# Performance work log

Measured on AMD Instinct MI355X. Metric: run time of the kernel, lower is better.

Reference implementation:

```python
import math
import jax, jax.numpy as jnp
from jax import lax

D_MODEL = 1024
BATCH = 8
SEQ = 8192
DEPTH = 2

CTX_LEN = 256
GRID_W = 64
QBLOCK = 128
WINDOW = 128
ROPE_THETA = 10000.0
EPS = 1e-6
NEG_INF = -1e30
D_FF = 2816
N_SUBLAYERS = 3
N_BRANCH = 4

HEAD_DIM = 64
GQA_HEADS = 4
GQA_KV_HEADS = 2
MLA_HEADS = 4
MLA_Q_RANK = 256
MLA_KV_RANK = 128
MLA_NOPE = 64
MLA_ROPE = 32
MLA_V = 64
DIFF_HEADS = 4
DIFF_QK = 32
DIFF_V = 2 * DIFF_QK
SWA_HEADS = 4
SWA_KV_HEADS = 2
BRANCH_W = 256

GQA_COLS = (GQA_HEADS + 2 * GQA_KV_HEADS) * HEAD_DIM
MLA_COLS = MLA_Q_RANK + MLA_KV_RANK + MLA_ROPE
DIFF_COLS = DIFF_HEADS * (4 * DIFF_QK + DIFF_V)
SWA_COLS = (SWA_HEADS + 2 * SWA_KV_HEADS) * HEAD_DIM
GATE_COLS = N_BRANCH * D_MODEL
IN_SPLITS = [GQA_COLS, GQA_COLS + MLA_COLS, GQA_COLS + MLA_COLS + DIFF_COLS,
             GQA_COLS + MLA_COLS + DIFF_COLS + SWA_COLS]
IN_COLS = IN_SPLITS[-1] + GATE_COLS

GQA_SCALE = HEAD_DIM ** -0.5
MLA_SCALE = (MLA_NOPE + MLA_ROPE) ** -0.5
DIFF_SCALE = DIFF_QK ** -0.5


def rms_norm(x, g):
    xf = x.astype(jnp.float32)
    y = xf * lax.rsqrt(jnp.mean(xf * xf, axis=-1, keepdims=True) + EPS)
    return (y * g.astype(jnp.float32)).astype(x.dtype)


def adaln(x, g, shift, scale):
    return rms_norm(x, g) * (1 + scale[:, None, :]) + shift[:, None, :]


def swiglu(x, w_gate, w_up, w_down):
    return (jax.nn.silu(x @ w_gate) * (x @ w_up)) @ w_down


def ffn_half(x, mod_s, g_pre, g_post, w_gate, w_up, w_down):
    u = adaln(x, g_pre, mod_s[:, 0], mod_s[:, 1])
    return x + 0.5 * mod_s[:, 2][:, None, :] * rms_norm(swiglu(u, w_gate, w_up, w_down), g_post)


def axial_rope_tables(n_tokens, rot_dim):
    rows = n_tokens // GRID_W
    row = jnp.repeat(jnp.arange(rows, dtype=jnp.float32), GRID_W)
    col = jnp.tile(jnp.arange(GRID_W, dtype=jnp.float32), rows)
    half = rot_dim // 2
    inv_freq = ROPE_THETA ** (-jnp.arange(0, half, 2, dtype=jnp.float32) / half)
    ang_r = row[:, None] * inv_freq[None, :]
    ang_c = col[:, None] * inv_freq[None, :]
    return (jnp.cos(ang_r), jnp.sin(ang_r), jnp.cos(ang_c), jnp.sin(ang_c))


def _rotate(x, cos, sin):
    n = x.shape[-1] // 2
    x1, x2 = x[..., :n], x[..., n:]
    cos, sin = cos[:, None, :], sin[:, None, :]
    return jnp.concatenate([x1 * cos - x2 * sin, x2 * cos + x1 * sin], axis=-1)


def apply_axial_rope(x, rope):
    if rope is None:
        return x
    cos_r, sin_r, cos_c, sin_c = rope
    h = x.shape[-1] // 2
    out = jnp.concatenate([_rotate(x[..., :h], cos_r, sin_r), _rotate(x[..., h:], cos_c, sin_c)], axis=-1)
    return out.astype(x.dtype)


def q_heads(q, n_kv):
    B, T, H, d = q.shape
    return q.reshape(B, T, n_kv, H // n_kv, d).transpose(0, 2, 3, 1, 4)


def kv_heads(k):
    return k.transpose(0, 2, 1, 3)


def merge_heads(o):
    B, K, G, T, d = o.shape
    return o.transpose(0, 3, 1, 2, 4).reshape(B, T, K * G * d)


def gqa_proj(h, n_heads, n_kv, rope, q_gain=None, k_gain=None):
    B, T, _ = h.shape
    q, k, v = jnp.split(h, [n_heads * HEAD_DIM, (n_heads + n_kv) * HEAD_DIM], axis=-1)
    q = q.reshape(B, T, n_heads, HEAD_DIM)
    k = k.reshape(B, T, n_kv, HEAD_DIM)
    v = v.reshape(B, T, n_kv, HEAD_DIM)
    if q_gain is not None:
        q = rms_norm(q, q_gain)
        k = rms_norm(k, k_gain)
    q = apply_axial_rope(q, rope)
    k = apply_axial_rope(k, rope)
    return q_heads(q, n_kv), kv_heads(k), kv_heads(v)


def mla_proj(h, q_gain, kv_gain, w_uq, w_ukv, rope):
    B, T, _ = h.shape
    c_q, c_kv, k_pe = jnp.split(h, [MLA_Q_RANK, MLA_Q_RANK + MLA_KV_RANK], axis=-1)
    q = (rms_norm(c_q, q_gain) @ w_uq).reshape(B, T, MLA_HEADS, MLA_NOPE + MLA_ROPE)
    kv = (rms_norm(c_kv, kv_gain) @ w_ukv).reshape(B, T, MLA_HEADS, MLA_NOPE + MLA_V)
    q_nope, q_pe = q[..., :MLA_NOPE], q[..., MLA_NOPE:]
    k_nope, v = kv[..., :MLA_NOPE], kv[..., MLA_NOPE:]
    q_pe = apply_axial_rope(q_pe, rope)
    k_pe = apply_axial_rope(k_pe[:, :, None, :], rope)
    q = jnp.concatenate([q_nope, q_pe], axis=-1)
    k = jnp.concatenate([k_nope, jnp.broadcast_to(k_pe, (B, T, MLA_HEADS, MLA_ROPE))], axis=-1)
    return q_heads(q, MLA_HEADS), kv_heads(k), kv_heads(v)


def diff_proj(h, rope):
    B, T, _ = h.shape
    q, k, v = jnp.split(h, [2 * DIFF_HEADS * DIFF_QK, 4 * DIFF_HEADS * DIFF_QK], axis=-1)
    q = apply_axial_rope(q.reshape(B, T, 2 * DIFF_HEADS, DIFF_QK), rope).reshape(B, T, DIFF_HEADS, 2, DIFF_QK)
    k = apply_axial_rope(k.reshape(B, T, 2 * DIFF_HEADS, DIFF_QK), rope).reshape(B, T, DIFF_HEADS, 2, DIFF_QK)
    v = v.reshape(B, T, DIFF_HEADS, DIFF_V)
    return (q_heads(q[..., 0, :], DIFF_HEADS), q_heads(q[..., 1, :], DIFF_HEADS),
            kv_heads(k[..., 0, :]), kv_heads(k[..., 1, :]), kv_heads(v))


def sweep_query_blocks(block_fn, *qs):
    S = qs[0].shape[-2]
    nb = S // QBLOCK

    def split(a):
        return jnp.moveaxis(a.reshape(a.shape[:-2] + (nb, QBLOCK, a.shape[-1])), -3, 0)

    out = lax.map(lambda xs: block_fn(xs[0], *xs[1]), (jnp.arange(nb), tuple(split(a) for a in qs)))
    out = jnp.moveaxis(out, 0, -3)
    return out.reshape(out.shape[:-3] + (S, out.shape[-1]))


def _scores(q, k, scale):
    return jnp.einsum('bkgqd,bktd->bkgqt', q, k, preferred_element_type=jnp.float32) * scale


def _weigh(p, v):
    return jnp.einsum('bkgqt,bktd->bkgqd', p.astype(v.dtype), v)


def _sink_column(sink, s):
    return jnp.broadcast_to(sink.astype(jnp.float32)[None, :, :, None, None], s.shape[:-1] + (1,))


def dense_attention(q, k, v, scale, sink=None):
    def block(b, qb):
        s = _scores(qb, k, scale)
        if sink is None:
            return _weigh(jax.nn.softmax(s, axis=-1), v)
        p = jax.nn.softmax(jnp.concatenate([s, _sink_column(sink, s)], axis=-1), axis=-1)[..., :-1]
        return _weigh(p, v)
    return sweep_query_blocks(block, q)


def diff_attention(q1, q2, k1, k2, v, lam, scale):
    def block(b, q1b, q2b):
        p = (jax.nn.softmax(_scores(q1b, k1, scale), axis=-1)
             - lam * jax.nn.softmax(_scores(q2b, k2, scale), axis=-1))
        return _weigh(p, v)
    return sweep_query_blocks(block, q1, q2)


def window_attention(q, k, v, k_ctx, v_ctx, sink, scale):
    S = q.shape[-2]
    pad = ((0, 0), (0, 0), (QBLOCK, QBLOCK), (0, 0))
    k_pad, v_pad = jnp.pad(k, pad), jnp.pad(v, pad)
    qi = jnp.arange(QBLOCK)[:, None]
    kj = jnp.arange(3 * QBLOCK)[None, :]
    band = jnp.abs(kj - qi - QBLOCK) <= WINDOW

    def block(b, qb):
        kb = lax.dynamic_slice_in_dim(k_pad, b * QBLOCK, 3 * QBLOCK, axis=2)
        vb = lax.dynamic_slice_in_dim(v_pad, b * QBLOCK, 3 * QBLOCK, axis=2)
        j = (b - 1) * QBLOCK + kj
        allowed = band & (j >= 0) & (j < S)
        s_lat = jnp.where(allowed, _scores(qb, kb, scale), NEG_INF)
        s_ctx = _scores(qb, k_ctx, scale)
        s = jnp.concatenate([s_ctx, s_lat, _sink_column(sink, s_lat)], axis=-1)
        p = jax.nn.softmax(s, axis=-1)[..., :-1]
        return _weigh(p, jnp.concatenate([v_ctx, vb], axis=2))
    return sweep_query_blocks(block, q)


def diff_finish(o, gain, lam_init):
    return merge_heads(rms_norm(o, gain) * (1 - lam_init))


def diff_lambda_init(layer):
    return 0.8 - 0.6 * math.exp(-0.3 * layer)


def merge_branches(h_gate, outs, w_branch, w_out):
    g = jax.nn.sigmoid(h_gate.reshape(h_gate.shape[:-1] + (N_BRANCH, D_MODEL)))
    y = g[..., 0, :] * (outs[0] @ w_branch[0])
    for i in range(1, N_BRANCH):
        y = y + g[..., i, :] * (outs[i] @ w_branch[i])
    return y @ w_out


def token_mixers(u, u_c, w_in, gqa_q_norm, gqa_k_norm, mla_q_norm, mla_kv_norm, mla_w_uq, mla_w_ukv,
                 diff_lambda, diff_subln, swa_sink, w_branch, w_out, lam_init, ropes, need_ctx):
    h = jnp.split(u @ w_in, IN_SPLITS, axis=-1)
    hc = jnp.split(u_c @ w_in, IN_SPLITS, axis=-1)
    sink = swa_sink.reshape(SWA_KV_HEADS, SWA_HEADS // SWA_KV_HEADS)
    lf = diff_lambda.astype(jnp.float32)
    lam = jnp.exp(jnp.sum(lf[0] * lf[1])) - jnp.exp(jnp.sum(lf[2] * lf[3])) + lam_init

    def cat(a_ctx, a_lat):
        return jnp.concatenate([a_ctx, a_lat], axis=2)

    qa, ka, va = gqa_proj(h[0], GQA_HEADS, GQA_KV_HEADS, ropes[HEAD_DIM], gqa_q_norm, gqa_k_norm)
    qa_c, ka_c, va_c = gqa_proj(hc[0], GQA_HEADS, GQA_KV_HEADS, None, gqa_q_norm, gqa_k_norm)
    qm, km, vm = mla_proj(h[1], mla_q_norm, mla_kv_norm, mla_w_uq, mla_w_ukv, ropes[MLA_ROPE])
    qm_c, km_c, vm_c = mla_proj(hc[1], mla_q_norm, mla_kv_norm, mla_w_uq, mla_w_ukv, None)
    q1, q2, k1, k2, vd = diff_proj(h[2], ropes[DIFF_QK])
    q1_c, q2_c, k1_c, k2_c, vd_c = diff_proj(hc[2], None)
    qs, ks, vs = gqa_proj(h[3], SWA_HEADS, SWA_KV_HEADS, ropes[HEAD_DIM])
    qs_c, ks_c, vs_c = gqa_proj(hc[3], SWA_HEADS, SWA_KV_HEADS, None)

    outs = [merge_heads(dense_attention(qa, cat(ka_c, ka), cat(va_c, va), GQA_SCALE)),
            merge_heads(dense_attention(qm, cat(km_c, km), cat(vm_c, vm), MLA_SCALE)),
            diff_finish(diff_attention(q1, q2, cat(k1_c, k1), cat(k2_c, k2), cat(vd_c, vd), lam, DIFF_SCALE),
                        diff_subln, lam_init),
            merge_heads(window_attention(qs, ks, vs, ks_c, vs_c, sink, GQA_SCALE))]
    y = merge_branches(h[4], outs, w_branch, w_out)
    if not need_ctx:
        return y, None
    outs_c = [merge_heads(dense_attention(qa_c, ka_c, va_c, GQA_SCALE)),
              merge_heads(dense_attention(qm_c, km_c, vm_c, MLA_SCALE)),
              diff_finish(diff_attention(q1_c, q2_c, k1_c, k2_c, vd_c, lam, DIFF_SCALE), diff_subln, lam_init),
              merge_heads(dense_attention(qs_c, ks_c, vs_c, GQA_SCALE, sink))]
    return y, merge_branches(hc[4], outs_c, w_branch, w_out)

# ... rest of the reference not shown
```

## Files before the change

kernel.hip:

```cpp
#include <hip/hip_runtime.h>
#include <hip/hip_cooperative_groups.h>
#include <cstdio>
#include <cstdint>
namespace cg = cooperative_groups;

#define LAS __attribute__((address_space(3)))
typedef unsigned short bf16_t;
typedef short bf16x8 __attribute__((ext_vector_type(8)));
typedef short s16x4 __attribute__((ext_vector_type(4)));
typedef float f32x4 __attribute__((ext_vector_type(4)));
typedef float f32x16 __attribute__((ext_vector_type(16)));
typedef unsigned u32x4 __attribute__((ext_vector_type(4)));
typedef unsigned u32x2 __attribute__((ext_vector_type(2)));

constexpr int DM = 1024, NB = 8, SEQ = 8192, CTX = 256, RPB = SEQ + CTX, R = NB * RPB, DFF = 2816;
constexpr int NHIN = 2304, INCOLS = 6304, GATE0 = 2208;
constexpr int MODW = 9216;
constexpr float EPS = 1e-6f;
constexpr float LOG2E = 1.4426950408889634f;
constexpr float QS_GQA = 0.125f * LOG2E, QS_MLA = 0.10206207261596577f * LOG2E, QS_DIFF = 0.17677669529663687f * LOG2E;

constexpr size_t MiB = 1u << 20;
constexpr size_t WS_MOD = 0;
constexpr size_t WS_XC = 2 * MiB;
// ... 71 lines not shown
#pragma unroll
            for (int ai = 0; ai < 2; ++ai)
#pragma unroll
                for (int m = 0; m < 4; ++m) { bf16_t* rowp = O + (size_t)(row0 + ai * HALF + m * 16) * ldc + col0;
#pragma unroll
                    for (int bj = 0; bj < 2; ++bj) { const f32x4 v0 = acc[ai][bj][m][0], v1 = acc[ai][bj][m][1];
                        u32x4 w; w.x = cvt_pk_bf16(v0[0], v0[1]); w.y = cvt_pk_bf16(v0[2], v0[3]); w.z = cvt_pk_bf16(v1[0], v1[1]); w.w = cvt_pk_bf16(v1[2], v1[3]);
                        *(u32x4*)(rowp + bj * HALF) = w; } }
        } else if (mode == 1) {
            const int col0 = u.pn * HALF + wc * 32 + 8 * fq;
#pragma unroll
            for (int ai = 0; ai < 2; ++ai)
#pragma unroll
                for (int m = 0; m < 4; ++m) { bf16_t* rowp = O + (size_t)(row0 + ai * HALF + m * 16) * ldc + col0;
                    float h[8];
#pragma unroll
                    for (int n = 0; n < 2; ++n)
#pragma unroll
                        for (int e = 0; e < 4; ++e) { const float g = acc[ai][0][m][n][e], up = acc[ai][1][m][n][e]; h[n * 4 + e] = g * sigmoidf_(g) * up; }
                    u32x4 w; w.x = cvt_pk_bf16(h[0], h[1]); w.y = cvt_pk_bf16(h[2], h[3]); w.z = cvt_pk_bf16(h[4], h[5]); w.w = cvt_pk_bf16(h[6], h[7]);
                    *(u32x4*)rowp = w; }
        } else if (mode == 3) {
            const int col0 = u.pn * BM + wc * 32 + 8 * fq;
#pragma unroll
            for (int ai = 0; ai < 2; ++ai)
#pragma unroll
                for (int m = 0; m < 4; ++m) { bf16_t* rowp = O + (size_t)(row0 + ai * HALF + m * 16) * ldc + col0;
#pragma unroll
                    for (int bj = 0; bj < 2; ++bj) { const f32x4 v0 = acc[ai][bj][m][0], v1 = acc[ai][bj][m][1];
                        u32x4 w; w.x = cvt_pk_bf16(sigmoidf_(v0[0]), sigmoidf_(v0[1])); w.y = cvt_pk_bf16(sigmoidf_(v0[2]), sigmoidf_(v0[3]));
                        w.z = cvt_pk_bf16(sigmoidf_(v1[0]), sigmoidf_(v1[1])); w.w = cvt_pk_bf16(sigmoidf_(v1[2]), sigmoidf_(v1[3]));
                        *(u32x4*)(rowp + bj * HALF) = w; } }
        } else {
            const int gcol0 = u.pn * BM + wc * 32 + 8 * fq, col0 = u.pn * 64 + wc * 16 + 4 * fq;
#pragma unroll
            for (int ai = 0; ai < 2; ++ai)
#pragma unroll
                for (int m = 0; m < 4; ++m) { float y0 = 0.f, y1 = 0.f, y2 = 0.f, y3 = 0.f;
                    const bf16_t* gp = (const bf16_t*)scr + (size_t)(row0 + ai * HALF + m * 16) * 4096 + gcol0;
#pragma unroll
                    for (int bj = 0; bj < 2; ++bj) { const u32x4 w = *(const u32x4*)(gp + bj * HALF); const f32x4 v0 = acc[ai][bj][m][0], v1 = acc[ai][bj][m][1];
                        y0 += bflo(w.x) * v0[0] + bflo(w.z) * v1[0]; y1 += bfhi(w.x) * v0[1] + bfhi(w.z) * v1[1];
                        y2 += bflo(w.y) * v0[2] + bflo(w.w) * v1[2]; y3 += bfhi(w.y) * v0[3] + bfhi(w.w) * v1[3]; }
                    u32x2 o; o.x = cvt_pk_bf16(y0, y1); o.y = cvt_pk_bf16(y2, y3);
                    *(u32x2*)(O + (size_t)(row0 + ai * HALF + m * 16) * ldc + col0) = o; }
        }
    }
};

template <bool ZSKIP, class Sched>
__device__ __forceinline__ void gemm_phase(LAS unsigned char* lds, const Gemm g, const Sched& S, const Epi& E) {
    const int tid = ptid(), wid = __builtin_amdgcn_readfirstlane(tid >> 6), lane = tid & 63, wr = wid >> 2, wc = wid & 3, fr = lane & 15, fq = lane >> 4;
    const int K = g.K, nt = K / BK;
    unsigned voffA[2], voffB[2];
#pragma unroll
    for (int i = 0; i < 2; ++i) { int Rr, C; stage_rc(tid * 16 + i * 8192, Rr, C); const int Rb = (Rr & ~31) + perm32(Rr & 31);
        voffA[i] = (unsigned)(Rr * g.lda + C) * 2u; voffB[i] = (unsigned)(Rb * g.ldb + C) * 2u; }
    const size_t kstep = (size_t)(BK * 2);
    const size_t hsA = (size_t)HALF * g.lda * 2, hsB = (size_t)HALF * g.ldb * 2;
    const size_t tsA = 2 * hsA, tsB = 2 * hsB;
    const unsigned ldsw = (unsigned)wid * 1024u;
    const int aoff = lds_byte(wr * 64 + fr, fq * 8), boff = lds_byte(wc * 32 + fr, fq * 8);
#define PG8_SA(b, h) (((b) * 2 + (h)) * HTB)
#define PG8_SB(b, h) ((4 + (b) * 2 + (h)) * HTB)
#define PG8_STAGE(bufoff, gbase, voff) do { _Pragma("unroll") for (int _i = 0; _i < 2; ++_i) \
        __builtin_amdgcn_global_load_lds((const unsigned*)((const char*)(gbase) + (voff)[_i]), (LAS unsigned*)(lds + (bufoff) + ldsw + _i * 8192), 16, 0, 0); } while (0)
#define PG8_LDA(dst, b, h) do { _Pragma("unroll") for (int m = 0; m < 4; ++m) _Pragma("unroll") for (int k = 0; k < 2; ++k) dst[m][k] = *(const LAS bf16x8*)(lds + PG8_SA(b, h) + aoff + m * 2048 + k * 1024); } while (0)
#define PG8_LDB(dst, b, h) do { _Pragma("unroll") for (int n = 0; n < 2; ++n) _Pragma("unroll") for (int k = 0; k < 2; ++k) dst[n][k] = *(const LAS bf16x8*)(lds + PG8_SB(b, h) + boff + n * 2048 + k * 1024); } while (0)
#define PG8_MMA(ai, bj, At, Bt) do { __builtin_amdgcn_s_setprio(1); _Pragma("unroll") for (int m = 0; m < 4; ++m) _Pragma("unroll") for (int n = 0; n < 2; ++n) _Pragma("unroll") for (int k = 0; k < 2; ++k) \
        acc[ai][bj][m][n] = __builtin_amdgcn_mfma_f32_16x16x32_bf16(Bt[n][k], At[m][k], acc[ai][bj][m][n], 0, 0, 0); __builtin_amdgcn_s_setprio(0); } while (0)
#define PG8_MMA1(ai, bj, nn, At, Bt) do { __builtin_amdgcn_s_setprio(1); _Pragma("unroll") for (int m = 0; m < 4; ++m) _Pragma("unroll") for (int k = 0; k < 2; ++k) \
        acc[ai][bj][m][nn] = __builtin_amdgcn_mfma_f32_16x16x32_bf16(Bt[nn][k], At[m][k], acc[ai][bj][m][nn], 0, 0, 0); __builtin_amdgcn_s_setprio(0); } while (0)
#define PG8_MMAZ(ai, At) do { if (zbr == 0) PG8_MMA1(ai, 0, 0, At, B0); else if (zbr == 1) PG8_MMA1(ai, 0, 1, At, B0); else if (zbr == 2) PG8_MMA1(ai, 1, 0, At, B1); else PG8_MMA1(ai, 1, 1, At, B1); } while (0)
#define PG8_MM2(ai, At) do { if constexpr (ZSKIP) PG8_MMAZ(ai, At); else { PG8_MMA(ai, 0, At, B0); PG8_MMA(ai, 1, At, B1); } } while (0)
#define PG8_WAIT_V(n) asm volatile("s_waitcnt vmcnt(" #n ")" ::: "memory")
#define PG8_WAIT_L(n) asm volatile("s_waitcnt lgkmcnt(" #n ")" ::: "memory")
#define PG8_BAR __builtin_amdgcn_s_barrier()
#define PG8_SCHED __builtin_amdgcn_sched_barrier(0)
#define PG8_UA(u) ((const char*)((u).kind ? g.A2 : g.A) + (size_t)(u).pm * tsA)
#define PG8_UB(u) ((const char*)((u).kind ? g.Bt2 : g.Bt) + (size_t)(u).pn * tsB)
    Unit cur, nxt; int ui = 0;
    if (!S.next(0, cur)) return;
    f32x4 acc[2][2][4][2];
#pragma unroll
    for (int a = 0; a < 2; ++a)
#pragma unroll
        for (int b = 0; b < 2; ++b)
#pragma unroll
            for (int m = 0; m < 4; ++m)
#pragma unroll
                for (int n = 0; n < 2; ++n) acc[a][b][m][n] = (f32x4){0.f, 0.f, 0.f, 0.f};
    bf16x8 At[4][2], B0[2][2], B1[2][2];
    const char* cA = PG8_UA(cur); const char* cB = PG8_UB(cur);
    {
        PG8_STAGE(PG8_SB(0, 0), cB, voffB); PG8_STAGE(PG8_SB(0, 1), cB + hsB, voffB); PG8_STAGE(PG8_SA(0, 0), cA, voffA); PG8_STAGE(PG8_SA(0, 1), cA + hsA, voffA);
        if (wr == 1) PG8_BAR;
        PG8_WAIT_V(2); PG8_BAR;
        PG8_STAGE(PG8_SB(1, 0), cB + kstep, voffB); PG8_STAGE(PG8_SA(1, 0), cA + kstep, voffA); PG8_STAGE(PG8_SB(1, 1), cB + hsB + kstep, voffB);
        PG8_WAIT_V(6); PG8_BAR;
    }
    for (;;) {
        const bool has_next = S.next(ui + 1, nxt);
        const char* nA = has_next ? PG8_UA(nxt) : cA; const char* nB = has_next ? PG8_UB(nxt) : cB;
        for (int t = 0; t < nt; t += 2) {
            const bool last = (t == nt - 2); const int zbr = t >> 2;
            const char* a1 = cA + (size_t)(t + 1) * kstep;
            const char* a2 = last ? nA : cA + (size_t)(t + 2) * kstep; const char* b2 = last ? nB : cB + (size_t)(t + 2) * kstep;
            const char* a3 = a2 + kstep; const char* b3 = b2 + kstep;
            PG8_LDB(B0, 0, 0); PG8_LDB(B1, 0, 1); PG8_SCHED; PG8_LDA(At, 0, 0); PG8_STAGE(PG8_SA(1, 1), a1 + hsA, voffA);
            PG8_WAIT_V(8); PG8_WAIT_L(0); PG8_BAR; PG8_MM2(0, At); PG8_BAR; PG8_SCHED;
            PG8_LDA(At, 0, 1); PG8_STAGE(PG8_SB(0, 0), b2, voffB); PG8_STAGE(PG8_SB(0, 1), b2 + hsB, voffB); PG8_STAGE(PG8_SA(0, 0), a2, voffA);
            PG8_WAIT_V(8); PG8_WAIT_L(0); PG8_BAR; PG8_MM2(1, At); PG8_BAR; PG8_SCHED;
            PG8_LDB(B0, 1, 0); PG8_LDB(B1, 1, 1); PG8_SCHED; PG8_LDA(At, 1, 0); PG8_STAGE(PG8_SA(0, 1), a2 + hsA, voffA);
            PG8_WAIT_V(8); PG8_WAIT_L(0); PG8_BAR; PG8_MM2(0, At); PG8_BAR; PG8_SCHED;
            PG8_LDA(At, 1, 1); PG8_STAGE(PG8_SB(1, 0), b3, voffB); PG8_STAGE(PG8_SB(1, 1), b3 + hsB, voffB); PG8_STAGE(PG8_SA(1, 0), a3, voffA);
            PG8_WAIT_V(8); PG8_WAIT_L(0); PG8_BAR; PG8_MM2(1, At); PG8_BAR; PG8_SCHED;
        }
        if (wr == 0) PG8_BAR;
        E(acc, cur, wr, wc, fr, fq);
        if (!has_next) break;
#pragma unroll
        for (int a = 0; a < 2; ++a)
#pragma unroll
            for (int b = 0; b < 2; ++b)
#pragma unroll
                for (int m = 0; m < 4; ++m)
#pragma unroll
                    for (int n = 0; n < 2; ++n) acc[a][b][m][n] = (f32x4){0.f, 0.f, 0.f, 0.f};
        cur = nxt; cA = nA; cB = nB; ++ui;
        if (wr == 1) PG8_BAR;
    }
    PG8_WAIT_V(0);
    PG8_BAR;
#undef PG8_SA
#undef PG8_SB
#undef PG8_STAGE
#undef PG8_LDA
#undef PG8_LDB
// ... 33 lines not shown
}

__device__ __forceinline__ void p0_phase(CArgs& a, LAS unsigned char* lds) {
    const int tid = ptid(), lane = tid & 63, wave = tid >> 6;
    float* MOD = (float*)(a.ws + WS_MOD);
    {
        LAS float* sl = (LAS float*)lds;
        LAS float* red = (LAS float*)(lds + 40960);
        for (int i = tid; i < 9 * 1024; i += 512) { const int r = i >> 10, k = i & 1023; const float v = r < 8 ? a.c[r * 1024 + k] : a.c_ctx[k]; sl[i] = v * sigmoidf_(v); }
        __syncthreads();
        for (int it = blockIdx.x; it < 2 * 144; it += gridDim.x) {
            const int l = it / 144, n0 = (it % 144) * 64;
            const float* W = a.w_mod + (size_t)l * 1024 * MODW + n0 + lane;
            float acc[9];
#pragma unroll
            for (int r = 0; r < 9; ++r) acc[r] = 0.f;
#pragma unroll 8
            for (int kk = 0; kk < 128; ++kk) { const int k = wave * 128 + kk; const float wv = W[(size_t)k * MODW];
#pragma unroll
                for (int r = 0; r < 9; ++r) acc[r] += sl[r * 1024 + k] * wv; }
#pragma unroll
            for (int r = 0; r < 9; ++r) red[(wave * 9 + r) * 64 + lane] = acc[r];
            __syncthreads();
            for (int i = tid; i < 9 * 64; i += 512) { const int r = i >> 6, cidx = i & 63; float s = a.b_mod[l * MODW + n0 + cidx];
#pragma unroll
                for (int w = 0; w < 8; ++w) s += red[(w * 9 + r) * 64 + cidx];
                MOD[((size_t)l * 9 + r) * MODW + n0 + cidx] = s; }
            __syncthreads();
        }
        __syncthreads();
    }
    LAS float* scr = (LAS float*)(lds + wave * 8448);
    const int gw = blockIdx.x * 8 + wave, NGW = gridDim.x * 8;
    constexpr int I_GU = 176 * 16, I_D = 32 * 44, I_IN = 72 * 16, I_G = 128 * 16, I_OUT = 32 * 16, I_MLA = 32 * 6;
    constexpr int I_LAYER = 2 * I_GU + 2 * I_D + I_IN + 2 * I_G + I_OUT + I_MLA;
    for (int it = gw; it < 2 * I_LAYER; it += NGW) {
        const int l = it / I_LAYER; int r = it % I_LAYER;
        unsigned char* wb = a.ws + WS_W + (size_t)l * W_LAYER;
        if (r < 2 * I_GU) { const int s = r / I_GU; r %= I_GU;
            const float* wg = a.w_gate + (size_t)(l * 2 + s) * 1024 * DFF; const float* wu = a.w_up + (size_t)(l * 2 + s) * 1024 * DFF;
            conv_item((bf16_t*)(wb + W_GU + s * W_GU_SZ), 1024, 176, r, scr, lane, [=](int n, int k) { const int j = (n >> 8) * 128 + (n & 127); return ((n >> 7) & 1) ? wu[(size_t)k * DFF + j] : wg[(size_t)k * DFF + j]; });
            continue; }
        r -= 2 * I_GU;
        if (r < 2 * I_D) { const int s = r / I_D; r %= I_D;
            const float* wd = a.w_down + (size_t)(l * 2 + s) * DFF * 1024;
            conv_item((bf16_t*)(wb + W_D + s * W_D_SZ), DFF, 32, r, scr, lane, [=](int n, int k) { return wd[(size_t)k * 1024 + n]; });
            continue; }
        r -= 2 * I_D;
        const float* win = a.w_in + (size_t)l * 1024 * INCOLS;
        if (r < I_IN) { conv_item((bf16_t*)(wb + W_IN), 1024, 72, r, scr, lane, [=](int n, int k) { return n < GATE0 ? win[(size_t)k * INCOLS + n] : 0.f; }); continue; }
        r -= I_IN;
        if (r < I_G) { conv_item((bf16_t*)(wb + W_G), 1024, 128, r, scr, lane, [=](int n, int k) {
                const int br = 2 * ((n >> 7) & 1) + ((n >> 2) & 1), ch = 64 * (n >> 8) + 16 * ((n >> 5) & 3) + 4 * ((n >> 3) & 3) + (n & 3);
                return win[(size_t)k * INCOLS + GATE0 + br * 1024 + ch]; }); continue; }
        r -= I_G;
        if (r < I_G) { const float* wbr = a.w_branch + (size_t)l * 4 * 256 * 1024;
            conv_item((bf16_t*)(wb + W_BR), 1024, 128, r, scr, lane, [=](int n, int k) {
                const int br = 2 * ((n >> 7) & 1) + ((n >> 2) & 1), ch = 64 * (n >> 8) + 16 * ((n >> 5) & 3) + 4 * ((n >> 3) & 3) + (n & 3);
                return (k >> 8) == br ? wbr[((size_t)br * 256 + (k & 255)) * 1024 + ch] : 0.f; }); continue; }
        r -= I_G;
        if (r < I_OUT) { const float* wo = a.w_out + (size_t)l * 1024 * 1024;
            conv_item((bf16_t*)(wb + W_OUT), 1024, 32, r, scr, lane, [=](int n, int k) { return wo[(size_t)k * 1024 + n]; }); continue; }
        r -= I_OUT;
        { const float* uq = a.w_uq + (size_t)l * 256 * 384; const float* ukv = a.w_ukv + (size_t)l * 128 * 512; const float* gq = a.mla_qn + l * 256; const float* gkv = a.mla_kvn + l * 128;
            conv_item((bf16_t*)(wb + W_MLA), 384, 32, r, scr, lane, [=](int n, int k) {
                float v = 0.f;
                if (n < 384) { if (k < 256) v = gq[k] * uq[(size_t)k * 384 + n]; }
                else if (n < 896) { if (k >= 256) v = gkv[k - 256] * ukv[(size_t)(k - 256) * 512 + (n - 384)]; }
                return v; }); }
    }
}

__device__ __forceinline__ void row_phase(CArgs& a, int l, bool first, const bf16_t* Y, int sub_y, float gscale, bf16_t* U, int sub_u, int l_u) {
    const int tid_ = ptid(); const int lane = tid_ & 63, wave = tid_ >> 6;
    const int gw = blockIdx.x * 8 + wave, NGW = gridDim.x * 8;
    const float* MOD = (const float*)(a.ws + WS_MOD);
    float* XC = (float*)(a.ws + WS_XC);
#pragma unroll 2
    for (int row = gw; row < R; row += NGW) {
        const int b = row / RPB, t = row % RPB; const bool isctx = t < CTX;
        const float* xs; float* xd;
        if (isctx) { const size_t o = (size_t)(b * CTX + t) * DM; xs = (first ? a.ctx : XC) + o; xd = XC + o; }
        else { const size_t o = (size_t)(b * SEQ + (t - CTX)) * DM; xs = (first ? a.x : a.out) + o; xd = a.out + o; }
        const int mrow = isctx ? 8 : b;
        f32x4 v[4];
#pragma unroll
        for (int j = 0; j < 4; ++j) v[j] = *(const f32x4*)(xs + 4 * lane + 256 * j);
        if (Y) {
            const float* md = MOD + ((size_t)l * 9 + mrow) * MODW + (sub_y * 3 + 2) * 1024;
            const float* gp = a.g_post + (l * 3 + sub_y) * 1024;
            f32x4 y[4]; float ss = 0.f;
#pragma unroll
            for (int j = 0; j < 4; ++j) { const u32x2 w = *(const u32x2*)(Y + (size_t)row * DM + 4 * lane + 256 * j);
                y[j] = (f32x4){bflo(w.x), bfhi(w.x), bflo(w.y), bfhi(w.y)}; ss += (y[j].x * y[j].x + y[j].y * y[j].y) + (y[j].z * y[j].z + y[j].w * y[j].w); }
            const float rs = __builtin_amdgcn_rsqf(wave_sum(ss) * (1.f / DM) + EPS) * gscale;
#pragma unroll
            for (int j = 0; j < 4; ++j) { const f32x4 g = *(const f32x4*)(md + 4 * lane + 256 * j), p = *(const f32x4*)(gp + 4 * lane + 256 * j);
                v[j] = v[j] + (y[j] * rs) * p * g; *(f32x4*)(xd + 4 * lane + 256 * j) = v[j]; }
        }
        if (U) {
            const float* md = MOD + ((size_t)l_u * 9 + mrow) * MODW + (sub_u * 3) * 1024;
            const float* gp = a.g_pre + (l_u * 3 + sub_u) * 1024;
            float ss = 0.f;
#pragma unroll
            for (int j = 0; j < 4; ++j) ss += (v[j].x * v[j].x + v[j].y * v[j].y) + (v[j].z * v[j].z + v[j].w * v[j].w);
            const float rs = __builtin_amdgcn_rsqf(wave_sum(ss) * (1.f / DM) + EPS);
#pragma unroll
            for (int j = 0; j < 4; ++j) { const f32x4 sh = *(const f32x4*)(md + 4 * lane + 256 * j), sc = *(const f32x4*)(md + 1024 + 4 * lane + 256 * j), p = *(const f32x4*)(gp + 4 * lane + 256 * j);
                const f32x4 u = (v[j] * rs) * p * (sc + 1.f) + sh;
                u32x2 w; w.x = pk2(u.x, u.y); w.y = pk2(u.z, u.w);
                *(u32x2*)(U + (size_t)row * DM + 4 * lane + 256 * j) = w; }
        }
    }
}

constexpr int VSTR = 136;
constexpr int TAB_OFF = 768 * VSTR;
__device__ __forceinline__ void rope64p(float& v0, float& v1, int l, bool lat, const LAS float* tab, int prow, int pcol) {
    if (!lat) return;
    const float p0 = __shfl_xor(v0, 8), p1 = __shfl_xor(v1, 8);
    const int lh = l & 31, pos = (lh & 16) ? pcol : prow, i0 = (2 * lh) & 15;
    const f32x4 cs = *(const LAS f32x4*)(tab + (pos * 16 + i0) * 2);
    const bool sec = (lh >> 3) & 1;
    v0 = sec ? v0 * cs[0] + p0 * cs[1] : v0 * cs[0] - p0 * cs[1];
    v1 = sec ? v1 * cs[2] + p1 * cs[3] : v1 * cs[2] - p1 * cs[3];
}
__device__ __forceinline__ void rope32p(float& v0, float& v1, int d0, bool lat, const LAS float* tab, int prow, int pcol) {
    if (!lat) return;
    const float p0 = __shfl_xor(v0, 4), p1 = __shfl_xor(v1, 4);
    const int pos = (d0 & 16) ? pcol : prow, i0 = d0 & 7;
    const LAS float* t = tab + (pos * 16 + 2 * i0) * 2;
    const float c0 = t[0], s0 = t[1], c1 = t[4], s1 = t[5];
    const bool sec = (d0 >> 3) & 1;
    v0 = sec ? v0 * c0 + p0 * s0 : v0 * c0 - p0 * s0;
    v1 = sec ? v1 * c1 + p1 * s1 : v1 * c1 - p1 * s1;
}
__device__ __forceinline__ float half_sum(float v) {
#pragma unroll
    for (int o = 1; o < 32; o <<= 1) v += __shfl_xor(v, o);
    return v;
}
__device__ __forceinline__ void prep_phase(CArgs& a, int l, LAS unsigned char* lds) {
    const int tid = ptid(), lane = tid & 63, wave = tid >> 6;
    bf16_t* HIN = (bf16_t*)(a.ws + WS_BIG); bf16_t* MUP = (bf16_t*)(a.ws + WS_Y); bf16_t* VT = (bf16_t*)(a.ws + WS_VT);
    LAS float* tab = (LAS float*)(lds + TAB_OFF);
    for (int i = tid; i < 128 * 16; i += 512) { const int pos = i >> 4, f = i & 15;
        const float invf = fexp2(-(float)(2 * f) * (1.f / 32.f) * 13.287712379549449f);
        float rev = (float)pos * invf * 0.15915494309189535f; rev -= __builtin_floorf(rev);
        tab[i * 2] = __builtin_amdgcn_cosf(rev); tab[i * 2 + 1] = __builtin_amdgcn_sinf(rev); }
    __syncthreads();
    const int lh = lane & 31;
    const float gq0 = a.gqa_qn[l * 64 + 2 * lh], gq1 = a.gqa_qn[l * 64 + 2 * lh + 1], gk0 = a.gqa_kn[l * 64 + 2 * lh], gk1 = a.gqa_kn[l * 64 + 2 * lh + 1];
#define LD2(p, v0, v1) do { const unsigned w_ = *(const unsigned*)(p); v0 = bflo(w_); v1 = bfhi(w_); } while (0)
#define ST2(p, v0, v1) do { *(unsigned*)(p) = pg8::cvt_pk_bf16(v0, v1); } while (0)
    for (int tile = blockIdx.x; tile < R / 64; tile += gridDim.x) {
        const int row0 = tile * 64, b = row0 / RPB, t0 = row0 % RPB;
        for (int rr = 0; rr < 8; ++rr) {
            const int tk = wave * 8 + rr, row = row0 + tk, t = t0 + tk; const bool lat = t >= CTX;
            const int tl = lat ? t - CTX : 0, prow = tl >> 6, pcol = tl & 63;
            bf16_t* __restrict__ h = HIN + (size_t)row * NHIN; bf16_t* __restrict__ mu = MUP + (size_t)row * 1024;
            LAS bf16_t* vst = (LAS bf16_t*)lds + tk;
#pragma unroll
            for (int j = 0; j < 3; ++j) { float v0, v1; LD2(h + 128 * j + 2 * lane, v0, v1);
                const float rs = __builtin_amdgcn_rsqf(half_sum(v0 * v0 + v1 * v1) * (1.f / 64.f) + EPS);
                v0 = v0 * rs * (j < 2 ? gq0 : gk0); v1 = v1 * rs * (j < 2 ? gq1 : gk1);
                rope64p(v0, v1, lane, lat, tab, prow, pcol);
                if (j < 2) { v0 *= QS_GQA; v1 *= QS_GQA; }
                ST2(h + 128 * j + 2 * lane, v0, v1); }
            { const unsigned w = *(const unsigned*)(h + 384 + 2 * lane); vst[(0 + 2 * lane) * (VSTR / 2)] = (bf16_t)(w & 0xffffu); vst[(0 + 2 * lane + 1) * (VSTR / 2)] = (bf16_t)(w >> 16); }
            float sq = 0.f, skv = 0.f;
#pragma unroll
            for (int j = 0; j < 2; ++j) { float v0, v1; LD2(h + 512 + 128 * j + 2 * lane, v0, v1); sq += v0 * v0 + v1 * v1; }
            { float v0, v1; LD2(h + 768 + 2 * lane, v0, v1); skv = v0 * v0 + v1 * v1; }
            const float rq = __builtin_amdgcn_rsqf(wave_sum(sq) * (1.f / 256.f) + EPS) * QS_MLA, rkv = __builtin_amdgcn_rsqf(wave_sum(skv) * (1.f / 128.f) + EPS);
#pragma unroll
            for (int j = 0; j < 3; ++j) { const int c = 128 * j + 2 * lane, e = c % 96; float v0, v1; LD2(mu + c, v0, v1); v0 *= rq; v1 *= rq;
                float r0 = v0, r1 = v1; rope32p(r0, r1, (e - 64) & 30, lat, tab, prow, pcol);
                if (e >= 64) { v0 = r0; v1 = r1; }
                ST2(mu + c, v0, v1); }
#pragma unroll
            for (int hh = 0; hh < 4; ++hh) { const int c = 384 + 128 * hh + 2 * lane; float v0, v1; LD2(mu + c, v0, v1); v0 *= rkv; v1 *= rkv;
                const unsigned w = pg8::cvt_pk_bf16(v0, v1);
                if (lane < 32) *(unsigned*)(mu + c) = w;
                else { vst[(128 + 64 * hh + 2 * (lane - 32)) * (VSTR / 2)] = (bf16_t)(w & 0xffffu); vst[(128 + 64 * hh + 2 * (lane - 32) + 1) * (VSTR / 2)] = (bf16_t)(w >> 16); } }
            { float v0, v1; LD2(h + 896 + 2 * (lane & 15), v0, v1); rope32p(v0, v1, 2 * (lane & 15), lat, tab, prow, pcol); if (lane < 16) ST2(mu + 896 + 2 * lane, v0, v1); }
#pragma unroll
            for (int j = 0; j < 4; ++j) { float v0, v1; LD2(h + 928 + 128 * j + 2 * lane, v0, v1); rope32p(v0, v1, (2 * lane) & 31, lat, tab, prow, pcol);
                if (j < 2) { v0 *= QS_DIFF; v1 *= QS_DIFF; }
                ST2(h + 928 + 128 * j + 2 * lane, v0, v1); }
// ... 267 lines not shown
    LAS unsigned char* lds = (LAS unsigned char*)lds_raw;
    cg::grid_group grid = cg::this_grid();
    const int lo = a_.ph_lo, hi = a_.ph_hi < NPHASE ? a_.ph_hi : NPHASE;
    { volatile LAS unsigned* st0 = (volatile LAS unsigned*)(lds + LDS_BARST); if (threadIdx.x < 2) st0[threadIdx.x] = 0u; }
    __syncthreads();
    { XcdBarrier b0 = xcd_barrier_post((unsigned*)(a_.ws + WS_BAR), (volatile LAS unsigned*)(lds + LDS_BARST)); (void)b0; }
    for (int ph = lo; ph < hi; ++ph) {
        CArgs* ap_ = (CArgs*)__builtin_amdgcn_kernarg_segment_ptr(); asm volatile("" : "+s"(ap_) :: "memory"); CArgs& a = *ap_;
        int G = gridDim.x, bx = blockIdx.x; asm volatile("" : "+s"(G), "+s"(bx));
        if (ph == 0) p0_phase(a, lds);
        else if (ph == 1) row_phase(a, 0, true, nullptr, 0, 0.f, (bf16_t*)(a.ws + WS_U), 0, 0);
        else {
            const int l = (ph - 2) / 16, k = (ph - 2) % 16;
            unsigned char* ws = a.ws;
            const unsigned char* wb = ws + WS_W + (size_t)l * W_LAYER;
            bf16_t* U = (bf16_t*)(ws + WS_U); bf16_t* Yb = (bf16_t*)(ws + WS_Y); bf16_t* BIG = (bf16_t*)(ws + WS_BIG);
            if (k == 5) prep_phase(a, l, lds);
#ifndef X_ATTN
            else if (k == 6) attn_phase(a, l, lds);
#endif
            else if (k == 2) row_phase(a, l, l == 0, Yb, 0, 0.5f, U, 1, l);
            else if (k == 12) row_phase(a, l, false, BIG, 1, 1.0f, U, 2, l);
            else if (k == 15) row_phase(a, l, false, Yb, 2, 0.5f, l == 0 ? U : nullptr, 0, l + 1);
            else {
                pg8::Gemm g; pg8::Epi E; int N; int dual = 0; int Mrows = R;
                g.A2 = nullptr; g.Bt2 = nullptr; E.scr = nullptr;
                if (k == 0 || k == 13) { const int s = k == 13; g.A = U; g.Bt = (const bf16_t*)(wb + W_GU + s * W_GU_SZ); g.lda = 1024; g.ldb = 1024; g.K = 1024; N = 5632; E.mode = 1; E.O = BIG; E.ldc = DFF; }
                else if (k == 1 || k == 14) { const int s = k == 14; g.A = BIG; g.Bt = (const bf16_t*)(wb + W_D + s * W_D_SZ); g.lda = DFF; g.ldb = DFF; g.K = DFF; N = 1024; E.mode = 0; E.O = Yb; E.ldc = 1024; }
                else if (k == 3) { g.A = U; g.Bt = (const bf16_t*)(wb + W_IN); g.lda = 1024; g.ldb = 1024; g.K = 1024; N = NHIN; E.mode = 0; E.O = BIG; E.ldc = NHIN; }
                else if (k == 4) { g.A = BIG + 512; g.Bt = (const bf16_t*)(wb + W_MLA); g.lda = NHIN; g.ldb = 384; g.K = 384; N = 1024; E.mode = 0; E.O = Yb; E.ldc = 1024; }
                else if (k == 7 || k == 9) { const size_t ro = (size_t)(k == 9) * 32768 * 1024; Mrows = (k == 9) ? R - 32768 : 32768;
                    g.A = U + ro; g.Bt = (const bf16_t*)(wb + W_G); g.lda = 1024; g.ldb = 1024; g.K = 1024; N = 4096; E.mode = 3; E.O = BIG; E.ldc = 4096; }
                else if (k == 8 || k == 10) { const size_t ro = (size_t)(k == 10) * 32768 * 1024; Mrows = (k == 10) ? R - 32768 : 32768;
                    g.A = (const bf16_t*)(ws + WS_OUTS) + ro; g.Bt = (const bf16_t*)(wb + W_BR); g.lda = 1024; g.ldb = 1024; g.K = 1024; N = 4096; E.mode = 4; E.O = Yb + ro; E.ldc = 1024; E.scr = (u32x4*)BIG; }
                else { g.A = Yb; g.Bt = (const bf16_t*)(wb + W_OUT); g.lda = 1024; g.ldb = 1024; g.K = 1024; N = 1024; E.mode = 0; E.O = BIG; E.ldc = 1024; }
                pg8::StaticOrder S; S.init(Mrows, N, G, bx, dual);
                if (k == 8 || k == 10) pg8::gemm_phase<true>(lds, g, S, E); else pg8::gemm_phase<false>(lds, g, S, E);
            }
        }
        if (ph + 1 < hi) {
            if (ph == lo) {
                asm volatile("s_waitcnt vmcnt(0) lgkmcnt(0)" ::: "memory");
                __syncthreads();
                if (ptid() < 64) { __builtin_amdgcn_fence(__ATOMIC_RELEASE, "agent"); asm volatile("s_waitcnt vmcnt(0)" ::: "memory"); }
                grid.sync();
                __builtin_amdgcn_fence(__ATOMIC_ACQUIRE, "agent");
                asm volatile("s_waitcnt vmcnt(0)" ::: "memory");
            } else {
                XcdBarrier bar; bar.bar = (unsigned*)(a.ws + WS_BAR); bar.x = xb_xcc_id(); bar.st = (volatile LAS unsigned*)(lds + LDS_BARST);
                xcd_barrier(bar);
                __builtin_amdgcn_fence(__ATOMIC_ACQUIRE, "agent");
                asm volatile("s_waitcnt vmcnt(0)" ::: "memory");
            }
        }
    }
}

extern "C" void kernel_launch(void* const* d_in, const int* in_sizes, int n_in, void* d_out, int out_size, void* d_ws, size_t ws_size, hipStream_t stream) {
    static int grid = 0;
    if (grid == 0) {
        int dev = 0, cus = 0;
        if (hipGetDevice(&dev) != hipSuccess || hipDeviceGetAttribute(&cus, hipDeviceAttributeMultiprocessorCount, dev) != hipSuccess) { grid = -1; return; }
        if (hipFuncSetAttribute((const void*)fwd_kernel, hipFuncAttributeMaxDynamicSharedMemorySize, LDS_BYTES) != hipSuccess) { fprintf(stderr, "hipFuncSetAttribute failed\n"); grid = -1; return; }
        int per_cu = 0;
        if (hipOccupancyMaxActiveBlocksPerMultiprocessor(&per_cu, (const void*)fwd_kernel, 512, LDS_BYTES) != hipSuccess || per_cu < 1) fprintf(stderr, "occupancy query: %d\n", per_cu);
        (void)hipGetLastError();
        grid = cus;
// ... 13 lines not shown
```

Before: 16.38 ms.

## Fold branch gates into accumulator rescaling to shrink branch GEMM to N=1024

The branch projection GEMM was computed as N=4096, with a block-diagonal zero-skipping weight layout, and then gate-weighted and summed in the epilogue. It now runs as a dense K=1024 to N=1024 GEMM. At each branch boundary along K, the accumulator is rescaled by the ratio of consecutive gates, and the epilogue multiplies by the last gate. This cuts redundant output columns and the padded weight conversion. In exchange it adds gate loads mid-loop and divides by gates clamped to 1e-6, which risks precision loss when a gate is near zero. The change also makes the RoPE helpers branch-free and unrolls the prep row loop.

```diff
diff --git a/kernel.hip b/kernel.hip
--- a/kernel.hip
+++ b/kernel.hip
@@ -127,23 +127,40 @@
                         w.z = cvt_pk_bf16(sigmoidf_(v1[0]), sigmoidf_(v1[1])); w.w = cvt_pk_bf16(sigmoidf_(v1[2]), sigmoidf_(v1[3]));
                         *(u32x4*)(rowp + bj * HALF) = w; } }
         } else {
-            const int gcol0 = u.pn * BM + wc * 32 + 8 * fq, col0 = u.pn * 64 + wc * 16 + 4 * fq;
+            const int col0 = u.pn * BM + wc * 32 + 8 * fq;
 #pragma unroll
             for (int ai = 0; ai < 2; ++ai)
 #pragma unroll
-                for (int m = 0; m < 4; ++m) { float y0 = 0.f, y1 = 0.f, y2 = 0.f, y3 = 0.f;
-                    const bf16_t* gp = (const bf16_t*)scr + (size_t)(row0 + ai * HALF + m * 16) * 4096 + gcol0;
-#pragma unroll
-                    for (int bj = 0; bj < 2; ++bj) { const u32x4 w = *(const u32x4*)(gp + bj * HALF); const f32x4 v0 = acc[ai][bj][m][0], v1 = acc[ai][bj][m][1];
-                        y0 += bflo(w.x) * v0[0] + bflo(w.z) * v1[0]; y1 += bfhi(w.x) * v0[1] + bfhi(w.z) * v1[1];
-                        y2 += bflo(w.y) * v0[2] + bflo(w.w) * v1[2]; y3 += bfhi(w.y) * v0[3] + bfhi(w.w) * v1[3]; }
-                    u32x2 o; o.x = cvt_pk_bf16(y0, y1); o.y = cvt_pk_bf16(y2, y3);
-                    *(u32x2*)(O + (size_t)(row0 + ai * HALF + m * 16) * ldc + col0) = o; }
-        }
+                for (int m = 0; m < 4; ++m) { const size_t r = (size_t)(row0 + ai * HALF + m * 16);
+                    const bf16_t* gp = (const bf16_t*)scr + r * 4096 + 3 * 1024 + col0; bf16_t* rowp = O + r * ldc + col0;
+#pragma unroll
+                    for (int bj = 0; bj < 2; ++bj) { const u32x4 g = *(const u32x4*)(gp + bj * HALF); const f32x4 v0 = acc[ai][bj][m][0], v1 = acc[ai][bj][m][1];
+                        u32x4 w; w.x = cvt_pk_bf16(v0[0] * gclamp(bflo(g.x)), v0[1] * gclamp(bfhi(g.x))); w.y = cvt_pk_bf16(v0[2] * gclamp(bflo(g.y)), v0[3] * gclamp(bfhi(g.y)));
+                        w.z = cvt_pk_bf16(v1[0] * gclamp(bflo(g.z)), v1[1] * gclamp(bfhi(g.z))); w.w = cvt_pk_bf16(v1[2] * gclamp(bflo(g.w)), v1[3] * gclamp(bfhi(g.w)));
+                        *(u32x4*)(rowp + bj * HALF) = w; } }
+        }
+    }
+    static __device__ __forceinline__ float gclamp(float g) { return __builtin_fmaxf(g, 1e-6f); }
+    __device__ __forceinline__ void rescale(f32x4 (&acc)[2][2][4][2], const Unit& u, int i, int wr, int wc, int fr, int fq) const {
+        int row0 = u.pm * BM + wr * 64 + fr; const int col0 = u.pn * BM + wc * 32 + 8 * fq;
+        asm volatile("" : "+v"(row0));
+#pragma unroll
+        for (int ai = 0; ai < 2; ++ai)
+#pragma unroll
+            for (int m = 0; m < 4; ++m) { const bf16_t* gp = (const bf16_t*)scr + (size_t)(row0 + ai * HALF + m * 16) * 4096 + i * 1024 + col0;
+#pragma unroll
+                for (int bj = 0; bj < 2; ++bj) { const u32x4 ga = *(const u32x4*)(gp + bj * HALF), gb = *(const u32x4*)(gp + 1024 + bj * HALF);
+                    f32x4 r0, r1;
+                    r0[0] = gclamp(bflo(ga.x)) * frcp(gclamp(bflo(gb.x))); r0[1] = gclamp(bfhi(ga.x)) * frcp(gclamp(bfhi(gb.x)));
+                    r0[2] = gclamp(bflo(ga.y)) * frcp(gclamp(bflo(gb.y))); r0[3] = gclamp(bfhi(ga.y)) * frcp(gclamp(bfhi(gb.y)));
+                    r1[0] = gclamp(bflo(ga.z)) * frcp(gclamp(bflo(gb.z))); r1[1] = gclamp(bfhi(ga.z)) * frcp(gclamp(bfhi(gb.z)));
+                    r1[2] = gclamp(bflo(ga.w)) * frcp(gclamp(bflo(gb.w))); r1[3] = gclamp(bfhi(ga.w)) * frcp(gclamp(bfhi(gb.w)));
+                    acc[ai][bj][m][0] = acc[ai][bj][m][0] * r0; acc[ai][bj][m][1] = acc[ai][bj][m][1] * r1; }
+                if (m == 3) asm volatile("" ::: "memory"); }
     }
 };
 
-template <bool ZSKIP, class Sched>
+template <bool HOOK, class Sched>
 __device__ __forceinline__ void gemm_phase(LAS unsigned char* lds, const Gemm g, const Sched& S, const Epi& E) {
     const int tid = ptid(), wid = __builtin_amdgcn_readfirstlane(tid >> 6), lane = tid & 63, wr = wid >> 2, wc = wid & 3, fr = lane & 15, fq = lane >> 4;
     const int K = g.K, nt = K / BK;
@@ -167,7 +184,7 @@
 #define PG8_MMA1(ai, bj, nn, At, Bt) do { __builtin_amdgcn_s_setprio(1); _Pragma("unroll") for (int m = 0; m < 4; ++m) _Pragma("unroll") for (int k = 0; k < 2; ++k) \
         acc[ai][bj][m][nn] = __builtin_amdgcn_mfma_f32_16x16x32_bf16(Bt[nn][k], At[m][k], acc[ai][bj][m][nn], 0, 0, 0); __builtin_amdgcn_s_setprio(0); } while (0)
 #define PG8_MMAZ(ai, At) do { if (zbr == 0) PG8_MMA1(ai, 0, 0, At, B0); else if (zbr == 1) PG8_MMA1(ai, 0, 1, At, B0); else if (zbr == 2) PG8_MMA1(ai, 1, 0, At, B1); else PG8_MMA1(ai, 1, 1, At, B1); } while (0)
-#define PG8_MM2(ai, At) do { if constexpr (ZSKIP) PG8_MMAZ(ai, At); else { PG8_MMA(ai, 0, At, B0); PG8_MMA(ai, 1, At, B1); } } while (0)
+#define PG8_MM2(ai, At) do { PG8_MMA(ai, 0, At, B0); PG8_MMA(ai, 1, At, B1); } while (0)
 #define PG8_WAIT_V(n) asm volatile("s_waitcnt vmcnt(" #n ")" ::: "memory")
 #define PG8_WAIT_L(n) asm volatile("s_waitcnt lgkmcnt(" #n ")" ::: "memory")
 #define PG8_BAR __builtin_amdgcn_s_barrier()
@@ -198,7 +215,8 @@
         const bool has_next = S.next(ui + 1, nxt);
         const char* nA = has_next ? PG8_UA(nxt) : cA; const char* nB = has_next ? PG8_UB(nxt) : cB;
         for (int t = 0; t < nt; t += 2) {
-            const bool last = (t == nt - 2); const int zbr = t >> 2;
+            const bool last = (t == nt - 2);
+            if constexpr (HOOK) { if (t == 4 || t == 8 || t == 12) { PG8_SCHED; E.rescale(acc, cur, (t >> 2) - 1, wr, wc, fr, fq); PG8_SCHED; } }
             const char* a1 = cA + (size_t)(t + 1) * kstep;
             const char* a2 = last ? nA : cA + (size_t)(t + 2) * kstep; const char* b2 = last ? nB : cB + (size_t)(t + 2) * kstep;
             const char* a3 = a2 + kstep; const char* b3 = b2 + kstep;
@@ -298,8 +316,8 @@
     }
     LAS float* scr = (LAS float*)(lds + wave * 8448);
     const int gw = blockIdx.x * 8 + wave, NGW = gridDim.x * 8;
-    constexpr int I_GU = 176 * 16, I_D = 32 * 44, I_IN = 72 * 16, I_G = 128 * 16, I_OUT = 32 * 16, I_MLA = 32 * 6;
-    constexpr int I_LAYER = 2 * I_GU + 2 * I_D + I_IN + 2 * I_G + I_OUT + I_MLA;
+    constexpr int I_GU = 176 * 16, I_D = 32 * 44, I_IN = 72 * 16, I_G = 128 * 16, I_BR = 32 * 16, I_OUT = 32 * 16, I_MLA = 32 * 6;
+    constexpr int I_LAYER = 2 * I_GU + 2 * I_D + I_IN + I_G + I_BR + I_OUT + I_MLA;
     for (int it = gw; it < 2 * I_LAYER; it += NGW) {
         const int l = it / I_LAYER; int r = it % I_LAYER;
         unsigned char* wb = a.ws + WS_W + (size_t)l * W_LAYER;
@@ -316,15 +334,11 @@
         const float* win = a.w_in + (size_t)l * 1024 * INCOLS;
         if (r < I_IN) { conv_item((bf16_t*)(wb + W_IN), 1024, 72, r, scr, lane, [=](int n, int k) { return n < GATE0 ? win[(size_t)k * INCOLS + n] : 0.f; }); continue; }
         r -= I_IN;
-        if (r < I_G) { conv_item((bf16_t*)(wb + W_G), 1024, 128, r, scr, lane, [=](int n, int k) {
-                const int br = 2 * ((n >> 7) & 1) + ((n >> 2) & 1), ch = 64 * (n >> 8) + 16 * ((n >> 5) & 3) + 4 * ((n >> 3) & 3) + (n & 3);
-                return win[(size_t)k * INCOLS + GATE0 + br * 1024 + ch]; }); continue; }
+        if (r < I_G) { conv_item((bf16_t*)(wb + W_G), 1024, 128, r, scr, lane, [=](int n, int k) { return win[(size_t)k * INCOLS + GATE0 + n]; }); continue; }
         r -= I_G;
-        if (r < I_G) { const float* wbr = a.w_branch + (size_t)l * 4 * 256 * 1024;
-            conv_item((bf16_t*)(wb + W_BR), 1024, 128, r, scr, lane, [=](int n, int k) {
-                const int br = 2 * ((n >> 7) & 1) + ((n >> 2) & 1), ch = 64 * (n >> 8) + 16 * ((n >> 5) & 3) + 4 * ((n >> 3) & 3) + (n & 3);
-                return (k >> 8) == br ? wbr[((size_t)br * 256 + (k & 255)) * 1024 + ch] : 0.f; }); continue; }
-        r -= I_G;
+        if (r < I_BR) { const float* wbr = a.w_branch + (size_t)l * 4 * 256 * 1024;
+            conv_item((bf16_t*)(wb + W_BR), 1024, 32, r, scr, lane, [=](int n, int k) { return wbr[(size_t)k * 1024 + n]; }); continue; }
+        r -= I_BR;
         if (r < I_OUT) { const float* wo = a.w_out + (size_t)l * 1024 * 1024;
             conv_item((bf16_t*)(wb + W_OUT), 1024, 32, r, scr, lane, [=](int n, int k) { return wo[(size_t)k * 1024 + n]; }); continue; }
         r -= I_OUT;
@@ -383,23 +397,20 @@
 constexpr int VSTR = 136;
 constexpr int TAB_OFF = 768 * VSTR;
 __device__ __forceinline__ void rope64p(float& v0, float& v1, int l, bool lat, const LAS float* tab, int prow, int pcol) {
-    if (!lat) return;
     const float p0 = __shfl_xor(v0, 8), p1 = __shfl_xor(v1, 8);
     const int lh = l & 31, pos = (lh & 16) ? pcol : prow, i0 = (2 * lh) & 15;
     const f32x4 cs = *(const LAS f32x4*)(tab + (pos * 16 + i0) * 2);
     const bool sec = (lh >> 3) & 1;
-    v0 = sec ? v0 * cs[0] + p0 * cs[1] : v0 * cs[0] - p0 * cs[1];
-    v1 = sec ? v1 * cs[2] + p1 * cs[3] : v1 * cs[2] - p1 * cs[3];
+    const float c0 = lat ? cs[0] : 1.f, s0 = lat ? (sec ? cs[1] : -cs[1]) : 0.f, c1 = lat ? cs[2] : 1.f, s1 = lat ? (sec ? cs[3] : -cs[3]) : 0.f;
+    v0 = v0 * c0 + p0 * s0; v1 = v1 * c1 + p1 * s1;
 }
 __device__ __forceinline__ void rope32p(float& v0, float& v1, int d0, bool lat, const LAS float* tab, int prow, int pcol) {
-    if (!lat) return;
     const float p0 = __shfl_xor(v0, 4), p1 = __shfl_xor(v1, 4);
     const int pos = (d0 & 16) ? pcol : prow, i0 = d0 & 7;
     const LAS float* t = tab + (pos * 16 + 2 * i0) * 2;
-    const float c0 = t[0], s0 = t[1], c1 = t[4], s1 = t[5];
     const bool sec = (d0 >> 3) & 1;
-    v0 = sec ? v0 * c0 + p0 * s0 : v0 * c0 - p0 * s0;
-    v1 = sec ? v1 * c1 + p1 * s1 : v1 * c1 - p1 * s1;
+    const float c0 = lat ? t[0] : 1.f, s0 = lat ? (sec ? t[1] : -t[1]) : 0.f, c1 = lat ? t[4] : 1.f, s1 = lat ? (sec ? t[5] : -t[5]) : 0.f;
+    v0 = v0 * c0 + p0 * s0; v1 = v1 * c1 + p1 * s1;
 }
 __device__ __forceinline__ float half_sum(float v) {
 #pragma unroll
@@ -407,7 +418,7 @@
     return v;
 }
 __device__ __forceinline__ void prep_phase(CArgs& a, int l, LAS unsigned char* lds) {
-    const int tid = ptid(), lane = tid & 63, wave = tid >> 6;
+    const int tid = ptid(), lane = tid & 63, wave = __builtin_amdgcn_readfirstlane(tid >> 6);
     bf16_t* HIN = (bf16_t*)(a.ws + WS_BIG); bf16_t* MUP = (bf16_t*)(a.ws + WS_Y); bf16_t* VT = (bf16_t*)(a.ws + WS_VT);
     LAS float* tab = (LAS float*)(lds + TAB_OFF);
     for (int i = tid; i < 128 * 16; i += 512) { const int pos = i >> 4, f = i & 15;
@@ -421,6 +432,7 @@
 #define ST2(p, v0, v1) do { *(unsigned*)(p) = pg8::cvt_pk_bf16(v0, v1); } while (0)
     for (int tile = blockIdx.x; tile < R / 64; tile += gridDim.x) {
         const int row0 = tile * 64, b = row0 / RPB, t0 = row0 % RPB;
+#pragma unroll 4
         for (int rr = 0; rr < 8; ++rr) {
             const int tk = wave * 8 + rr, row = row0 + tk, t = t0 + tk; const bool lat = t >= CTX;
             const int tl = lat ? t - CTX : 0, prow = tl >> 6, pcol = tl & 63;
@@ -754,7 +766,7 @@
                 else if (k == 7 || k == 9) { const size_t ro = (size_t)(k == 9) * 32768 * 1024; Mrows = (k == 9) ? R - 32768 : 32768;
                     g.A = U + ro; g.Bt = (const bf16_t*)(wb + W_G); g.lda = 1024; g.ldb = 1024; g.K = 1024; N = 4096; E.mode = 3; E.O = BIG; E.ldc = 4096; }
                 else if (k == 8 || k == 10) { const size_t ro = (size_t)(k == 10) * 32768 * 1024; Mrows = (k == 10) ? R - 32768 : 32768;
-                    g.A = (const bf16_t*)(ws + WS_OUTS) + ro; g.Bt = (const bf16_t*)(wb + W_BR); g.lda = 1024; g.ldb = 1024; g.K = 1024; N = 4096; E.mode = 4; E.O = Yb + ro; E.ldc = 1024; E.scr = (u32x4*)BIG; }
+                    g.A = (const bf16_t*)(ws + WS_OUTS) + ro; g.Bt = (const bf16_t*)(wb + W_BR); g.lda = 1024; g.ldb = 1024; g.K = 1024; N = 1024; E.mode = 4; E.O = Yb + ro; E.ldc = 1024; E.scr = (u32x4*)BIG; }
                 else { g.A = Yb; g.Bt = (const bf16_t*)(wb + W_OUT); g.lda = 1024; g.ldb = 1024; g.K = 1024; N = 1024; E.mode = 0; E.O = BIG; E.ldc = 1024; }
                 pg8::StaticOrder S; S.init(Mrows, N, G, bx, dual);
                 if (k == 8 || k == 10) pg8::gemm_phase<true>(lds, g, S, E); else pg8::gemm_phase<false>(lds, g, S, E);
```

Result: no change. 16.26 ms (-0.7%).
